# Kernel optimization log

Measured on AMD Instinct MI355X. Metric: run time of the kernel, lower is better.

Reference implementation:

```python
import jax
import jax.numpy as jnp
from jax import lax

D_MODEL = 1024
BATCH = 16
SEQ = 256
DEPTH = 4
DEC_BATCH = 2
DEC_SEQ = 1024
PAST_LEN = 512

GRID_W = 64
N_AB = (DEPTH + 1) // 2
N_C = DEPTH // 2
D_FF = 4 * D_MODEL
EPS = 1e-6
ROPE_BASE = 10000.0
Q_BLOCK = 128
H_A = 4
DK_A = D_MODEL // 16
DV_A = D_MODEL // 8
GK_RANK = 16
GATE_NORM = 16.0
GLA_CHUNK = 64
H_B = 8
KV_B = 2
G_B = H_B // KV_B
D_B = 64
WINDOW = 128
WIN_BLOCK = 128
AB_SPLITS = (H_A * DK_A, H_A * DK_A, H_A * DV_A, H_A * DV_A, 2 * GK_RANK, H_B * D_B, KV_B * D_B, KV_B * D_B)
AB_IN = 2 * H_A * DK_A + 2 * H_A * DV_A + 2 * GK_RANK + H_B * D_B + 2 * KV_B * D_B
MIX_AB = H_A * DV_A + H_B * D_B
H_C = 16
NOPE_C = 64
ROPE_C = 32
V_C = 64
Q_LORA = 384
KV_LORA = 256
DOWN_C = Q_LORA + KV_LORA + ROPE_C


def rmsnorm(x, g):
    xf = x.astype(jnp.float32)
    y = xf * lax.rsqrt(jnp.mean(xf * xf, axis=-1, keepdims=True) + EPS)
    return (y * g.astype(jnp.float32)).astype(x.dtype)


def split_last(x, sizes):
    out, o = [], 0
    for s in sizes:
        out.append(x[..., o:o + s])
        o += s
    return out


def rope_2d(x, rows, cols):
    hd = x.shape[-1]
    nf = hd // 4
    inv = ROPE_BASE ** (-jnp.arange(nf, dtype=jnp.float32) / nf)
    ang = jnp.stack([rows[:, None] * inv, cols[:, None] * inv], axis=1)
    ang = ang.reshape((ang.shape[0],) + (1,) * (x.ndim - 3) + (2, nf))
    cos, sin = jnp.cos(ang), jnp.sin(ang)
    xr = x.astype(jnp.float32).reshape(x.shape[:-1] + (2, 2, nf))
    x1, x2 = xr[..., 0, :], xr[..., 1, :]
    out = jnp.stack([x1 * cos - x2 * sin, x1 * sin + x2 * cos], axis=-2)
    return out.reshape(x.shape).astype(x.dtype)


def adaln(cvec, w_mod, b_mod):
    m = jax.nn.silu(cvec) @ w_mod + b_mod
    m = m.reshape(cvec.shape[0], 1, 6, D_MODEL)
    return [m[:, :, i] for i in range(6)]


def pre(x, g, shift, scale):
    return rmsnorm(x, g) * (1 + scale) + shift


def post(x, out, g, gate):
    return x + gate * rmsnorm(out, g)


def sq_relu_mlp(h, w1, w2):
    return jnp.square(jax.nn.relu(h @ w1)) @ w2


def gla_chunked(q, k, v, g, s0):
    B, L, H, _ = q.shape
    dv = v.shape[-1]
    nc = L // GLA_CHUNK

    def chunks(a):
        return a.astype(jnp.float32).reshape(B, nc, GLA_CHUNK, H, a.shape[-1]).transpose(1, 0, 3, 2, 4)

    causal = jnp.tril(jnp.ones((GLA_CHUNK, GLA_CHUNK), dtype=bool))

    def step(s, inp):
        qc, kc, vc, gc = inp
        b = jnp.cumsum(gc, axis=2)
        o_inter = jnp.einsum('bhtd,bhde->bhte', qc * jnp.exp(b), s)
        diff = b[:, :, :, None, :] - b[:, :, None, :, :]
        decay = jnp.exp(jnp.where(causal[:, :, None], diff, -jnp.inf))
        att = jnp.einsum('bhtsd,bhsd->bhts', qc[:, :, :, None, :] * decay, kc)
        o_intra = jnp.einsum('bhts,bhse->bhte', att, vc)
        b_last = b[:, :, -1:, :]
        s_new = jnp.exp(b_last[:, :, 0, :])[..., None] * s + jnp.einsum('bhsd,bhse->bhde', kc * jnp.exp(b_last - b), vc)
        return s_new, o_inter + o_intra

    s_fin, o = lax.scan(step, s0.astype(jnp.float32), (chunks(q), chunks(k), chunks(v), chunks(g)))
    o = o.transpose(1, 0, 3, 2, 4).reshape(B, L, H, dv)
    return o, s_fin


def dense_attn(q, k, v, scale, sink=None):
    B, Lq, KV, G, d = q.shape
    nb = Lq // Q_BLOCK
    qb = q.reshape(B, nb, Q_BLOCK, KV, G, d).transpose(1, 0, 2, 3, 4, 5)

    def block(qblk):
        s = jnp.einsum('bqkgd,bskd->bkgqs', qblk, k).astype(jnp.float32) * scale
        if sink is not None:
            sk = jnp.broadcast_to(sink.astype(jnp.float32).reshape(1, KV, G, 1, 1), s.shape[:-1] + (1,))
            p = jax.nn.softmax(jnp.concatenate([sk, s], axis=-1), axis=-1)[..., 1:]
        else:
            p = jax.nn.softmax(s, axis=-1)
        return jnp.einsum('bkgqs,bskd->bqkgd', p.astype(v.dtype), v)

    o = lax.map(block, qb)
    return o.transpose(1, 0, 2, 3, 4, 5).reshape(B, Lq, KV, G, v.shape[-1])


def banded_attn(q, k, v, k_ctx, v_ctx, scale, sink):
    B, L, KV, G, d = q.shape
    W = WIN_BLOCK
    nb = L // W
    Lc = k_ctx.shape[1]
    qb = q.reshape(B, nb, W, KV, G, d)

    def band(a):
        ap = jnp.pad(a, ((0, 0), (W, W), (0, 0), (0, 0))).reshape(B, nb + 2, W, KV, a.shape[-1])
        return jnp.concatenate([ap[:, :-2], ap[:, 1:-1], ap[:, 2:]], axis=2)

    kb, vb = band(k), band(v)
    qi = jnp.arange(L).reshape(nb, W)
    ki = jnp.arange(nb)[:, None] * W - W + jnp.arange(3 * W)[None, :]
    mask = (ki[:, None, :] >= 0) & (ki[:, None, :] < L) & (jnp.abs(qi[:, :, None] - ki[:, None, :]) <= WINDOW)
    s_loc = jnp.einsum('bnqkgd,bnskd->bnkgqs', qb, kb).astype(jnp.float32) * scale
    s_loc = jnp.where(mask[None, :, None, None], s_loc, -jnp.inf)
    s_ctx = jnp.einsum('bnqkgd,bckd->bnkgqc', qb, k_ctx).astype(jnp.float32) * scale
    s_sink = jnp.broadcast_to(sink.astype(jnp.float32).reshape(1, 1, KV, G, 1, 1), s_ctx.shape[:-1] + (1,))
    p = jax.nn.softmax(jnp.concatenate([s_sink, s_ctx, s_loc], axis=-1), axis=-1)
    p_ctx = p[..., 1:1 + Lc].astype(v.dtype)
    p_loc = p[..., 1 + Lc:].astype(v.dtype)
    o = jnp.einsum('bnkgqc,bckd->bnqkgd', p_ctx, v_ctx) + jnp.einsum('bnkgqs,bnskd->bnqkgd', p_loc, vb)
    return o.reshape(B, L, KV, G, v.shape[-1])


def mixer_ab(h, w_in, w_gk_f, b_gk_f, w_gk_b, b_gk_b, g_gla, sink, w_out, ctx=None, pos=None):
    B, L, _ = h.shape
    q_a, k_a, v_a, g_a, gk_lo, q_b, k_b, v_b = split_last(h @ w_in, AB_SPLITS)
    q_a = q_a.reshape(B, L, H_A, DK_A) * (DK_A ** -0.5)
    k_a = k_a.reshape(B, L, H_A, DK_A)
    v_a = v_a.reshape(B, L, H_A, DV_A)

    def log_decay(lo, w, b):
        return (jax.nn.log_sigmoid((lo @ w + b).astype(jnp.float32)) / GATE_NORM).reshape(B, L, H_A, DK_A)

    ld_f = log_decay(gk_lo[..., :GK_RANK], w_gk_f, b_gk_f)
    ld_b = log_decay(gk_lo[..., GK_RANK:], w_gk_b, b_gk_b)
    if ctx is None:
        s0_f = jnp.zeros((B, H_A, DK_A, DV_A), jnp.float32)
        s0_b = jnp.zeros((B, H_A, DK_A, DV_A), jnp.float32)
    else:
        s0_f, s0_b, k_ctx, v_ctx = ctx
    rev = lambda a: jnp.flip(a, axis=1)
    o_fwd, s_fwd = gla_chunked(q_a, k_a, v_a, ld_f, s0_f)
    o_bwd, s_bwd = gla_chunked(rev(q_a), rev(k_a), rev(v_a), rev(ld_b), s0_b)
    o_gla = (o_fwd + rev(o_bwd)).astype(h.dtype)
    o_gla = rmsnorm(o_gla, g_gla) * jax.nn.silu(g_a.reshape(B, L, H_A, DV_A))

    q_b = q_b.reshape(B, L, H_B, D_B)
    k_b = k_b.reshape(B, L, KV_B, D_B)
    v_b = v_b.reshape(B, L, KV_B, D_B)
    scale = D_B ** -0.5
    sink_g = sink.reshape(KV_B, G_B)
    if ctx is None:
        o_swa = dense_attn(q_b.reshape(B, L, KV_B, G_B, D_B), k_b, v_b, scale, sink_g)
        new = (s_fwd.astype(h.dtype), s_bwd.astype(h.dtype), k_b, v_b)
    else:
        rows, cols = pos
        q_b = rope_2d(q_b, rows, cols)
        k_b = rope_2d(k_b, rows, cols)
        o_swa = banded_attn(q_b.reshape(B, L, KV_B, G_B, D_B), k_b, v_b, k_ctx, v_ctx, scale, sink_g)
        new = None
    out = jnp.concatenate([o_gla.reshape(B, L, H_A * DV_A), o_swa.reshape(B, L, H_B * D_B)], axis=-1) @ w_out
    return out, new


def mla_expand(c_kv, k_rope, w_ukv):
    B, L, _ = c_kv.shape
    kv = (c_kv @ w_ukv).reshape(B, L, H_C, NOPE_C + V_C)
    k = jnp.concatenate([kv[..., :NOPE_C], jnp.broadcast_to(k_rope[:, :, None, :], (B, L, H_C, ROPE_C))], axis=-1)
    return k, kv[..., NOPE_C:]


def mixer_c(h, w_down, g_q, g_kv, w_uq, w_ukv, w_o, ctx=None, pos=None):
    B, L, _ = h.shape
    c_q, c_kv, k_rope = split_last(h @ w_down, (Q_LORA, KV_LORA, ROPE_C))
    q = (rmsnorm(c_q, g_q) @ w_uq).reshape(B, L, H_C, NOPE_C + ROPE_C)
    c_kv = rmsnorm(c_kv, g_kv)
    if ctx is None:
        k, v = mla_expand(c_kv, k_rope, w_ukv)
        new = (c_kv, k_rope)
    else:
        rows, cols = pos
        q = jnp.concatenate([q[..., :NOPE_C], rope_2d(q[..., NOPE_C:], rows, cols)], axis=-1)
        k, v = mla_expand(c_kv, rope_2d(k_rope, rows, cols), w_ukv)
        ckv_ctx, kr_ctx = ctx
        k_c, v_c = mla_expand(ckv_ctx, kr_ctx, w_ukv)
        k = jnp.concatenate([k_c, k], axis=1)
        v = jnp.concatenate([v_c, v], axis=1)
        new = None
    o = dense_attn(q[:, :, :, None, :], k, v, (NOPE_C + ROPE_C) ** -0.5)
    return o.reshape(B, L, H_C * V_C) @ w_o, new


def setup_inputs(seed: int = 0) -> dict:
    key = jax.random.key(seed)
    ks = jax.random.split(key, 32)

    def nrm(k, shape, scale):
        return jax.random.normal(k, shape, jnp.float32) * scale

    return {
        'x_prompt': nrm(ks[0], (BATCH, SEQ, D_MODEL), 1.0),
        'x_sample': nrm(ks[1], (DEC_BATCH, DEC_SEQ, D_MODEL), 1.0),
        'state_gla_fwd': nrm(ks[2], (DEC_BATCH, N_AB, H_A, DK_A, DV_A), 0.5),
        'state_gla_bwd': nrm(ks[3], (DEC_BATCH, N_AB, H_A, DK_A, DV_A), 0.5),
        'cache_swa_k': nrm(ks[4], (DEC_BATCH, N_AB, PAST_LEN, KV_B, D_B), 1.0),
        'cache_swa_v': nrm(ks[5], (DEC_BATCH, N_AB, PAST_LEN, KV_B, D_B), 1.0),
        'cache_mla_ckv': nrm(ks[6], (DEC_BATCH, N_C, PAST_LEN, KV_LORA), 1.0),
        'cache_mla_kr': nrm(ks[7], (DEC_BATCH, N_C, PAST_LEN, ROPE_C), 1.0),
        'c': nrm(ks[8], (DEC_BATCH, D_MODEL), 1.0),
        'c_ctx': nrm(ks[9], (D_MODEL,), 1.0),
        'w_mod': nrm(ks[10], (DEPTH, D_MODEL, 6 * D_MODEL), 0.5 * D_MODEL ** -0.5),
        'b_mod': nrm(ks[11], (DEPTH, 6 * D_MODEL), 0.02),
        'g_norm': 1.0 + nrm(ks[12], (DEPTH, 4, D_MODEL), 0.05),
        'w_ff1': nrm(ks[13], (DEPTH, D_MODEL, D_FF), D_MODEL ** -0.5),
        'w_ff2': nrm(ks[14], (DEPTH, D_FF, D_MODEL), D_FF ** -0.5),
        'w_in_ab': nrm(ks[15], (N_AB, D_MODEL, AB_IN), D_MODEL ** -0.5),
        'w_gk_f': nrm(ks[16], (N_AB, GK_RANK, H_A * DK_A), GK_RANK ** -0.5),
# ... rest of the reference not shown
```

## Files before the change

### kernel.hip

```cpp
#include <hip/hip_runtime.h>
#include <hip/hip_cooperative_groups.h>
#include <cstdio>
#include <cstdint>
namespace cg = cooperative_groups;

#ifndef MK_ONE_LAUNCH
#define MK_ONE_LAUNCH 1
#endif

#define LAS __attribute__((address_space(3)))
#define GAS __attribute__((address_space(1)))
typedef unsigned short bf16_t;
typedef short bf16x8 __attribute__((ext_vector_type(8)));
typedef float f32x4 __attribute__((ext_vector_type(4)));
typedef float f32x2 __attribute__((ext_vector_type(2)));
typedef unsigned u32x4 __attribute__((ext_vector_type(4)));
typedef unsigned u32x2 __attribute__((ext_vector_type(2)));

constexpr int D = 1024, TP = 4096, TS = 2048, T = TP + TS, FF = 4096;
constexpr int NPROJ = 2336, NPROJ_PAD = 2560, NDOWN = 672, NDOWN_PAD = 768;
constexpr int C_QA = 0, C_KA = 256, C_VA = 512, C_GA = 1024, C_LO = 1536, C_QB = 1568, C_KB = 2080, C_VB = 2208;
constexpr float EPS = 1e-6f;
constexpr int NTHREADS = 512, NWAVES = 8;
constexpr int LDS_BYTES = 147456;
// ... 281 lines not shown
#pragma unroll
                for (int q = 0; q < 16; ++q) s += red[(q * 3 + g) * 128 + jj];
                MOD[((size_t)l * 3 + g) * 6144 + jb * 128 + jj] = s + (a.in[11] + cx.z)[(size_t)l * 6144 + jb * 128 + jj]; }
            __syncthreads();
        }
    }
    __syncthreads();
    {
        LAS float* scr = (LAS float*)(lds + wave * 16384);
        const int gw = bid * NWAVES + wave, NGW = G * NWAVES;
        int mi = 0, base = 0;
        MatDesc m = get_mat(a, cx, 0);
        int g = gw;
        while (mi < 20 && g - base >= m.items) { base += m.items; ++mi; if (mi < 20) m = get_mat(a, cx, mi); }
        float wv[32];
        if (mi < 20) transpose_load(m.W, m.N, g - base, lane, wv);
        while (mi < 20) {
            const MatDesc mc = m; const int itc = g - base;
            g += NGW;
            while (mi < 20 && g - base >= m.items) { base += m.items; ++mi; if (mi < 20) m = get_mat(a, cx, mi); }
            float wn[32];
            if (mi < 20) transpose_load(m.W, m.N, g - base, lane, wn);
            transpose_finish(mc.N, mc.WT, mc.npad, mc.ksub, scr, itc, lane, wv);
#pragma unroll
            for (int i = 0; i < 32; ++i) wv[i] = wn[i];
        }
    }
    {
        const size_t gt = (size_t)bid * NTHREADS + tid, NGT = (size_t)G * NTHREADS;
        for (int i = 0; i < 2; ++i) {
            u32x4* z1 = (u32x4*)((bf16_t*)(ws + WS_WIN) + (size_t)i * NPROJ_PAD * D + (size_t)NPROJ * D);
            for (size_t x = gt; x < (size_t)(NPROJ_PAD - NPROJ) * D / 8; x += NGT) z1[x] = (u32x4){0u, 0u, 0u, 0u};
            for (int ks = 0; ks < 2; ++ks) {
                u32x4* z2 = (u32x4*)((bf16_t*)(ws + WS_WDOWN) + (size_t)i * NDOWN_PAD * D + (size_t)ks * NDOWN_PAD * (D / 2) + (size_t)NDOWN * (D / 2));
                for (size_t x = gt; x < (size_t)(NDOWN_PAD - NDOWN) * (D / 2) / 8; x += NGT) z2[x] = (u32x4){0u, 0u, 0u, 0u}; }
        }
        f32x2* tab64 = (f32x2*)(ws + WS_TAB); f32x2* tab32 = tab64 + 64 * 16;
        for (size_t x = gt; x < 64 * 16; x += NGT) { const int pos = (int)x >> 4, f = (int)x & 15; const float inv = powf(10000.f, -(float)f / 16.f); const float ang = (float)pos * inv; tab64[x] = (f32x2){cosf(ang), sinf(ang)}; }
        for (size_t x = gt; x < 64 * 8; x += NGT) { const int pos = (int)x >> 3, f = (int)x & 7; const float inv = powf(10000.f, -(float)f / 8.f); const float ang = (float)pos * inv; tab32[x] = (f32x2){cosf(ang), sinf(ang)}; }
        bf16_t* csk = (bf16_t*)(ws + WS_CSK); bf16_t* csv = (bf16_t*)(ws + WS_CSV);
        for (size_t x = gt; x < (size_t)2 * 2 * 512 * 128 / 4; x += NGT) {
            const size_t e = x * 4; const int b = (int)(e / (2 * 65536)), i = (int)(e / 65536) & 1; const size_t r = e % 65536;
            const size_t d = ((size_t)(i * 2 + b)) * 65536 + r;
            const f32x4 k = *(const f32x4*)((a.in[4] + cx.z) + e), v = *(const f32x4*)((a.in[5] + cx.z) + e);
            *(u32x2*)(csk + d) = (u32x2){pk2(k[0], k[1]), pk2(k[2], k[3])};
            *(u32x2*)(csv + d) = (u32x2){pk2(v[0], v[1]), pk2(v[2], v[3])};
        }
    }
}

__device__ __forceinline__ int mod_group(int r) { return r < TP ? 0 : 1 + ((r - TP) >> 10); }

__device__ __forceinline__ void pre_rows(const Args& a, const Ctx& cx, int l) {
    const int lane = cx.tid & 63, gw = cx.bid * NWAVES + (cx.tid >> 6), NGW = cx.G * NWAVES;
    const float* MOD = (const float*)(cx.ws + WS_MOD) + (size_t)l * 3 * 6144;
    const float* gA = (a.in[12] + cx.z) + (size_t)l * 4 * D;
    bf16_t* H = (bf16_t*)(cx.ws + WS_H);
    for (int r = gw; r < T; r += NGW) {
        const float* xr = (r < TP) ? (a.in[0] + cx.z) + (size_t)r * D : (a.in[1] + cx.z) + (size_t)(r - TP) * D;
        const float* m = MOD + (size_t)mod_group(r) * 6144;
        f32x4 v[4]; float s = 0.f;
#pragma unroll
        for (int j = 0; j < 4; ++j) { v[j] = *(const f32x4*)(xr + lane * 4 + 256 * j); s += v[j][0] * v[j][0] + v[j][1] * v[j][1] + v[j][2] * v[j][2] + v[j][3] * v[j][3]; }
        f32x4 vg[4], vsh[4], vsc[4];
#pragma unroll
        for (int j = 0; j < 4; ++j) { const int c = lane * 4 + 256 * j; vg[j] = *(const f32x4*)(gA + c); vsh[j] = *(const f32x4*)(m + c); vsc[j] = *(const f32x4*)(m + D + c); }
        const float rstd = rsqrtf(wave_sum(s) * (1.f / D) + EPS);
#pragma unroll
        for (int j = 0; j < 4; ++j) { const int c = lane * 4 + 256 * j;
            const f32x4 g = vg[j], sh = vsh[j], scl = vsc[j];
            const f32x4 h = v[j] * rstd * g * (scl + 1.f) + sh;
            *(u32x2*)(H + (size_t)r * D + c) = (u32x2){pk2(h[0], h[1]), pk2(h[2], h[3])}; }
    }
}

__device__ __forceinline__ void post_rows(const Args& a, const Ctx& cx, bool x_from_input, const float* gate_base  , const float* gB,
                                          bool has_next, const float* gC, const float* shift_base, const float* scale_base, bool dry) {
    constexpr int RB = 3;
    const int lane = cx.tid & 63, gw = cx.bid * NWAVES + (cx.tid >> 6), NGW = cx.G * NWAVES;
    const bf16_t* OUT = (const bf16_t*)(cx.ws + WS_OUT);
    bf16_t* H = dry ? (bf16_t*)(cx.ws + WS_U + 24 * MiB) : (bf16_t*)(cx.ws + WS_H);
    float* xout = dry ? (float*)(cx.ws + WS_U) : cx.out;
    for (int rb = gw * RB; rb < T; rb += NGW * RB) {
        f32x4 o[RB][4], x[RB][4]; float s[RB], s2[RB]; size_t mg[RB];
        const size_t mg0 = (size_t)mod_group(rb < T ? rb : T - 1) * 6144;
        f32x4 vgB[4], vgt[4];
#pragma unroll
        for (int j = 0; j < 4; ++j) { const int c = lane * 4 + 256 * j; vgB[j] = *(const f32x4*)(gB + c); vgt[j] = *(const f32x4*)(gate_base + mg0 + c); }
#pragma unroll
        for (int q = 0; q < RB; ++q) { const int r = (rb + q < T) ? rb + q : T - 1;
            const float* xr = x_from_input ? ((r < TP) ? (a.in[0] + cx.z) + (size_t)r * D : (a.in[1] + cx.z) + (size_t)(r - TP) * D) : cx.out + (size_t)r * D;
            mg[q] = (size_t)mod_group(r) * 6144;
#pragma unroll
            for (int j = 0; j < 4; ++j) { const int c = lane * 4 + 256 * j;
                { const u32x2 p0 = *(const u32x2*)(OUT + (size_t)r * D + c), p1 = *(const u32x2*)(OUT + OUT_SPLIT + (size_t)r * D + c);
                  o[q][j] = (f32x4){bflo(p0.x) + bflo(p1.x), bfhi(p0.x) + bfhi(p1.x), bflo(p0.y) + bflo(p1.y), bfhi(p0.y) + bfhi(p1.y)}; }
                x[q][j] = *(const f32x4*)(xr + c); } }
#pragma unroll
        for (int q = 0; q < RB; ++q) { float t = 0.f;
#pragma unroll
            for (int j = 0; j < 4; ++j) t += o[q][j][0] * o[q][j][0] + o[q][j][1] * o[q][j][1] + o[q][j][2] * o[q][j][2] + o[q][j][3] * o[q][j][3];
            s[q] = t; }
#pragma unroll
        for (int off = 1; off < 64; off <<= 1) {
#pragma unroll
            for (int q = 0; q < RB; ++q) s[q] += __shfl_xor(s[q], off); }
#pragma unroll
        for (int q = 0; q < RB; ++q) { const int r = rb + q; const float rstd = rsqrtf(s[q] * (1.f / D) + EPS); float t = 0.f;
            const bool same = (mg[q] == mg0);
#pragma unroll
            for (int j = 0; j < 4; ++j) { const int c = lane * 4 + 256 * j;
                const f32x4 gt = same ? vgt[j] : *(const f32x4*)(gate_base + mg[q] + c);
                x[q][j] = x[q][j] + gt * (o[q][j] * rstd * vgB[j]);
                if (r < T) *(f32x4*)(xout + (size_t)r * D + c) = x[q][j];
                t += x[q][j][0] * x[q][j][0] + x[q][j][1] * x[q][j][1] + x[q][j][2] * x[q][j][2] + x[q][j][3] * x[q][j][3]; }
            s2[q] = t; }
        if (has_next) {
            f32x4 vgC[4], vsh[4], vsc[4];
#pragma unroll
            for (int j = 0; j < 4; ++j) { const int c = lane * 4 + 256 * j; vgC[j] = *(const f32x4*)(gC + c); vsh[j] = *(const f32x4*)(shift_base + mg0 + c); vsc[j] = *(const f32x4*)(scale_base + mg0 + c); }
#pragma unroll
            for (int off = 1; off < 64; off <<= 1) {
#pragma unroll
                for (int q = 0; q < RB; ++q) s2[q] += __shfl_xor(s2[q], off); }
#pragma unroll
// ... 68 lines not shown
                    KR[(size_t)r * 32 + lane] = (bf16_t)f2bf(v);
                }
            }
        }
    }
}

struct KSeg { const bf16_t* K; int kstride; const bf16_t* K2; const bf16_t* V; int vstride; int k_lo, k_hi; int flags  ; };
struct AttnArgs { const bf16_t* Q; int qstride; int qpos0; int qrope  ; int nseg; KSeg seg0, seg1;
                  float m0, l0, scale; bf16_t* O; int ostride; const f32x2* tab64; };

__device__ __forceinline__ u32x4 rope8l(const u32x4 own, const u32x4 partner, int p, const LAS f32x2* tab) {
    float a[8], b[8], o[8]; unpack8(own, a); unpack8(partner, b);
#pragma unroll
    for (int e = 0; e < 8; ++e) { const f32x2 cs = tab[e]; o[e] = p ? (b[e] * cs[1] + a[e] * cs[0]) : (a[e] * cs[0] - b[e] * cs[1]); }
    return pack8(o);
}
__device__ __forceinline__ u32x4 rope8(const u32x4 own, const u32x4 partner, int p, const f32x2* tab) {
    float a[8], b[8], o[8]; unpack8(own, a); unpack8(partner, b);
#pragma unroll
    for (int e = 0; e < 8; ++e) { const f32x2 cs = tab[e]; o[e] = p ? (b[e] * cs[1] + a[e] * cs[0]) : (a[e] * cs[0] - b[e] * cs[1]); }
    return pack8(o);
}

template <int DQK, int QG>
__device__ __forceinline__ void attn_unit(LAS unsigned char* lds, const AttnArgs& A, const int tid) {
    constexpr int KT = 64;
    constexpr int QS = DQK + 8, VS = KT + 8, NCH = DQK / 8, NKS = DQK / 32, KCH = KT * NCH, KPT = (KCH + NTHREADS - 1) / NTHREADS, VPT = KT / 64, NT = KT / 16, NQ = 128 * QG;
    LAS bf16_t* Qs = (LAS bf16_t*)lds;
    LAS bf16_t* Ks = Qs + NQ * QS;
    LAS bf16_t* VT = Ks + 2 * KT * QS;
    LAS f32x2* TB = (LAS f32x2*)(VT + 2 * 64 * VS);
    const int lane = tid & 63, w = tid >> 6, fr = lane & 15, fq = lane >> 4;
    const int n0 = (A.seg0.k_hi - A.seg0.k_lo) / KT, n1 = (A.nseg > 1) ? ((A.seg1.k_hi - A.seg1.k_lo) / KT) : 0, ntiles = n0 + n1;
    int kkey[KPT], kch[KPT];
#pragma unroll
    for (int i = 0; i < KPT; ++i) { const int c = tid + i * NTHREADS; kkey[i] = c / NCH; kch[i] = c % NCH; }
    const int vkey = tid & 63, vch = tid >> 6;
    u32x4 kr[KPT], kp[KPT], vr[VPT]; int pf_kt = 0, pf_rope = 0, pf_mask = 0;
#define ATT_PREFETCH(j) do { const bool s0_ = (j) < n0; const KSeg S = s0_ ? A.seg0 : A.seg1; const int kt = s0_ ? (A.seg0.k_lo + KT * (j)) : (A.seg1.k_lo + KT * ((j) - n0)); \
        _Pragma("unroll") for (int i = 0; i < KPT; ++i) if (tid + i * NTHREADS < KCH) { const int d0 = kch[i] * 8; \
            if (DQK == 96 && kch[i] >= 8) kr[i] = *(const u32x4*)(S.K2 + (size_t)(kt + kkey[i]) * 32 + (d0 - 64)); \
            else { const bf16_t* src = S.K + (size_t)(kt + kkey[i]) * S.kstride; kr[i] = *(const u32x4*)(src + d0); if (DQK == 64 && (S.flags & 1)) kp[i] = *(const u32x4*)(src + (d0 ^ 16)); } } \
        _Pragma("unroll") for (int i = 0; i < VPT; ++i) vr[i] = *(const u32x4*)(S.V + (size_t)(kt + vkey + 64 * i) * S.vstride + vch * 8); \
        pf_kt = kt; pf_rope = S.flags & 1; pf_mask = S.flags & 2; } while (0)
#define ATT_WRITE(buf) do { LAS bf16_t* Kb = Ks + (buf) * KT * QS; LAS bf16_t* Vb = VT + (buf) * 64 * VS; \
        _Pragma("unroll") for (int i = 0; i < KPT; ++i) if (tid + i * NTHREADS < KCH) { u32x4 v = kr[i]; \
            if (DQK == 64 && pf_rope) { const int t = pf_kt + kkey[i], ch = kch[i], half = ch >> 2, p = (ch >> 1) & 1, f0 = (ch & 1) * 8, pos = half ? (t & 63) : (t >> 6); v = rope8l(v, kp[i], p, TB + pos * 16 + f0); } \
            *(LAS u32x4*)(Kb + kkey[i] * QS + kch[i] * 8) = v; } \
        _Pragma("unroll") for (int i = 0; i < VPT; ++i) { LAS bf16_t* dst = Vb + (vch * 8) * VS + vkey + 64 * i; const u32x4 v = vr[i]; \
          dst[0 * VS] = (bf16_t)(v.x & 0xffff); dst[1 * VS] = (bf16_t)(v.x >> 16); dst[2 * VS] = (bf16_t)(v.y & 0xffff); dst[3 * VS] = (bf16_t)(v.y >> 16); \
          dst[4 * VS] = (bf16_t)(v.z & 0xffff); dst[5 * VS] = (bf16_t)(v.z >> 16); dst[6 * VS] = (bf16_t)(v.w & 0xffff); dst[7 * VS] = (bf16_t)(v.w >> 16); } } while (0)
    ATT_PREFETCH(0);
    if (DQK == 64 && A.qrope == 1) { for (int x = tid; x < 64 * 16; x += NTHREADS) TB[x] = A.tab64[x]; }
    __syncthreads();
    for (int c = tid; c < NQ * NCH; c += NTHREADS) {
        const int qi = c / NCH, ch = c % NCH, d0 = ch * 8;
        const bf16_t* src = A.Q + (size_t)qi * A.qstride;
        u32x4 v = *(const u32x4*)(src + d0);
        const int t = A.qpos0 + qi;
        if (A.qrope == 1) { const int half = ch >> 2, p = (ch >> 1) & 1, f0 = (ch & 1) * 8, pos = half ? (t & 63) : (t >> 6);
            const u32x4 pv = *(const u32x4*)(src + (d0 ^ 16)); v = rope8(v, pv, p, A.tab64 + pos * 16 + f0); }
        else if (A.qrope == 2 && ch >= 8) { const int c2 = ch - 8, half = c2 >> 1, p = c2 & 1, pos = half ? (t & 63) : (t >> 6);
            const u32x4 pv = *(const u32x4*)(src + 64 + ((c2 ^ 1) * 8)); v = rope8(v, pv, p, A.tab64 + 64 * 16 + pos * 8); }
        *(LAS u32x4*)(Qs + qi * QS + d0) = v;
    }
    ATT_WRITE(0);
    int cur_kt = pf_kt, cur_mask = pf_mask;
    if (ntiles > 1) ATT_PREFETCH(1);
    __syncthreads();
    bf16x8 Qf[QG][NKS];
#pragma unroll
    for (int g = 0; g < QG; ++g)
#pragma unroll
        for (int ks = 0; ks < NKS; ++ks) Qf[g][ks] = *(const LAS bf16x8*)(Qs + (g * 128 + w * 16 + fr) * QS + ks * 32 + fq * 8);
    const float scl2 = A.scale * 1.4426950408889634f;
    float m[QG], l[QG];
    f32x4 Oa[QG][4];
#pragma unroll
    for (int g = 0; g < QG; ++g) { m[g] = (A.m0 > -1e29f) ? A.m0 * 1.4426950408889634f : A.m0; l[g] = (fq == 0) ? A.l0 : 0.f;
#pragma unroll
        for (int dt = 0; dt < 4; ++dt) Oa[g][dt] = (f32x4){0.f, 0.f, 0.f, 0.f}; }
    for (int j = 0; j < ntiles; ++j) {
        const LAS bf16_t* Kb = Ks + (j & 1) * KT * QS; const LAS bf16_t* Vb = VT + (j & 1) * 64 * VS;
        f32x4 st[QG][NT];
#pragma unroll
        for (int nt = 0; nt < NT; ++nt) {
#pragma unroll
            for (int g = 0; g < QG; ++g) st[g][nt] = (f32x4){0.f, 0.f, 0.f, 0.f};
#pragma unroll
            for (int ks = 0; ks < NKS; ++ks) { const bf16x8 kf = *(const LAS bf16x8*)(Kb + (nt * 16 + fr) * QS + ks * 32 + fq * 8);
#pragma unroll
                for (int g = 0; g < QG; ++g) st[g][nt] = MFMA16(kf, Qf[g][ks], st[g][nt]); } }
        bf16x8 pf[QG][KT / 32];
#pragma unroll
        for (int g = 0; g < QG; ++g) {
            const int qp = A.qpos0 + g * 128 + w * 16 + fr;
            float mx = -1e30f;
#pragma unroll
            for (int nt = 0; nt < NT; ++nt)
#pragma unroll
                for (int jj = 0; jj < 4; ++jj) { float sc = st[g][nt][jj] * scl2;
                    if (cur_mask) { const int kpos = cur_kt + nt * 16 + fq * 4 + jj; const int dd = qp - kpos; if (dd > 128 || dd < -128) sc = -1e30f; }
                    st[g][nt][jj] = sc; mx = fmaxf(mx, sc); }
            mx = xor16_max(mx); mx = xor32_max(mx);
            const float mn = fmaxf(m[g], mx), alpha = __builtin_amdgcn_exp2f(m[g] - mn);
            float rs = 0.f;
#pragma unroll
            for (int nt = 0; nt < NT; ++nt)
#pragma unroll
                for (int jj = 0; jj < 4; ++jj) { const float pe = __builtin_amdgcn_exp2f(st[g][nt][jj] - mn); st[g][nt][jj] = pe; rs += pe; }
            l[g] = l[g] * alpha + rs; m[g] = mn;
#pragma unroll
            for (int dt = 0; dt < 4; ++dt) Oa[g][dt] = Oa[g][dt] * alpha;
#pragma unroll
            for (int kk = 0; kk < KT / 32; ++kk) {
                u32x4 pb; pb.x = cvtpk(st[g][2 * kk][0], st[g][2 * kk][1]); pb.y = cvtpk(st[g][2 * kk][2], st[g][2 * kk][3]); pb.z = cvtpk(st[g][2 * kk + 1][0], st[g][2 * kk + 1][1]); pb.w = cvtpk(st[g][2 * kk + 1][2], st[g][2 * kk + 1][3]);
                pf[g][kk] = __builtin_bit_cast(bf16x8, pb); }
        }
#pragma unroll
        for (int kk = 0; kk < KT / 32; ++kk)
#pragma unroll
            for (int dt = 0; dt < 4; ++dt) {
                const LAS bf16_t* vp = Vb + (dt * 16 + fr) * VS + 32 * kk + fq * 4;
                const u32x2 v0 = *(const LAS u32x2*)vp, v1 = *(const LAS u32x2*)(vp + 16);
                const u32x4 vv = {v0.x, v0.y, v1.x, v1.y};
#pragma unroll
                for (int g = 0; g < QG; ++g) Oa[g][dt] = MFMA16(__builtin_bit_cast(bf16x8, vv), pf[g][kk], Oa[g][dt]);
            }
        if (j + 1 < ntiles) { ATT_WRITE((j + 1) & 1); cur_kt = pf_kt; cur_mask = pf_mask; if (j + 2 < ntiles) ATT_PREFETCH(j + 2); }
        __syncthreads();
    }
#undef ATT_PREFETCH
#undef ATT_WRITE
#pragma unroll
    for (int g = 0; g < QG; ++g) {
        float lg = xor16_add(l[g]); lg = xor32_add(lg);
        const float inv = 1.f / lg;
        bf16_t* op = A.O + (size_t)(g * 128 + w * 16 + fr) * A.ostride + fq * 4;
#pragma unroll
        for (int dt = 0; dt < 4; ++dt) *(u32x2*)(op + dt * 16) = (u32x2){pk2(Oa[g][dt][0] * inv, Oa[g][dt][1] * inv), pk2(Oa[g][dt][2] * inv, Oa[g][dt][3] * inv)};
    }
}

__device__ __forceinline__ void swa_unit(const Args& a, const Ctx& cx, LAS unsigned char* lds, int i, int u) {
    const bf16_t* PROJ = (const bf16_t*)(cx.ws + WS_PROJ); bf16_t* MIX = (bf16_t*)(cx.ws + WS_MIX);
    AttnArgs A;
    A.tab64 = (const f32x2*)(cx.ws + WS_TAB);
    A.qstride = NPROJ_PAD; A.ostride = D; A.scale = 0.125f; A.l0 = 1.f;
    int npass, rowq, hq;
    if (u < 128) {
        const int b = u >> 6, qt = u & 7, row0 = TP + b * 1024, q0 = qt * 128; hq = (u >> 3) & 7; const int kv = hq >> 2;
        A.qpos0 = q0; A.qrope = 1; A.nseg = 2; npass = 1; rowq = row0 + q0;
        const bf16_t* csk = (const bf16_t*)(cx.ws + WS_CSK) + ((size_t)(i * 2 + b)) * 65536 + kv * 64;
        const bf16_t* csv = (const bf16_t*)(cx.ws + WS_CSV) + ((size_t)(i * 2 + b)) * 65536 + kv * 64;
        A.seg0 = KSeg{csk, 128, nullptr, csv, 128, 0, 512, 0};
        const int lo = q0 - 128 < 0 ? 0 : q0 - 128, hi = q0 + 256 > 1024 ? 1024 : q0 + 256;
        A.seg1 = KSeg{PROJ + (size_t)row0 * NPROJ_PAD + C_KB + kv * 64, NPROJ_PAD, nullptr, PROJ + (size_t)row0 * NPROJ_PAD + C_VB + kv * 64, NPROJ_PAD, lo, hi, 3};
    } else {
        const int v = u - 128, b = v >> 3, row0 = b * 256; hq = v & 7; const int kv = hq >> 2;
        A.qpos0 = 0; A.qrope = 0; A.nseg = 1; npass = 2; rowq = row0;
        A.seg0 = KSeg{PROJ + (size_t)row0 * NPROJ_PAD + C_KB + kv * 64, NPROJ_PAD, nullptr, PROJ + (size_t)row0 * NPROJ_PAD + C_VB + kv * 64, NPROJ_PAD, 0, 256, 0};
        A.seg1 = A.seg0;
    }
    A.m0 = (a.in[21] + cx.z)[i * 8 + hq];
    for (int ps = 0; ps < npass; ++ps) {
        A.Q = PROJ + (size_t)(rowq + ps * 128) * NPROJ_PAD + C_QB + hq * 64;
        A.O = MIX + (size_t)(rowq + ps * 128) * D + 512 + hq * 64;
        if (ps) A.qpos0 += 128;
        attn_unit<64, 1>(lds, A, cx.tid);
    }
}
// ... 73 lines not shown
}
__device__ __forceinline__ void gla_vt_store(LAS unsigned char* lds, const int tid, const u32x4 (&vv)[2]) {
    const int s = tid & 63, e0 = (tid >> 6) * 16;
    LAS bf16_t* VT = (LAS bf16_t*)(lds + GL_VT);
#pragma unroll
    for (int q = 0; q < 2; ++q) { const u32x4 v = vv[q]; LAS bf16_t* dst = VT + (e0 + q * 8) * 72 + s;
        dst[0 * 72] = (bf16_t)(v.x & 0xffff); dst[1 * 72] = (bf16_t)(v.x >> 16); dst[2 * 72] = (bf16_t)(v.y & 0xffff); dst[3 * 72] = (bf16_t)(v.y >> 16);
        dst[4 * 72] = (bf16_t)(v.z & 0xffff); dst[5 * 72] = (bf16_t)(v.z >> 16); dst[6 * 72] = (bf16_t)(v.w & 0xffff); dst[7 * 72] = (bf16_t)(v.w >> 16); }
}

__device__ __forceinline__ void gla_local_unit(const Args& a, const Ctx& cx, LAS unsigned char* lds, int i, int u) {
    const int cg_ = u >> 2, h = u & 3, tok0 = cg_ * 64, tid = cx.tid, lane = tid & 63, w = tid >> 6, fr = lane & 15, fq = lane >> 4;
    const bf16_t* PROJ = (const bf16_t*)(cx.ws + WS_PROJ);
    float* LOC = (float*)(cx.ws + WS_LOC); float* DEC = (float*)(cx.ws + WS_DEC);
    u32x4 vpre[2]; gla_vt_load(PROJ, tok0, h, tid, vpre);
    const u32x4 kpre = *(const u32x4*)(PROJ + (size_t)(tok0 + (tid >> 3)) * NPROJ_PAD + C_KA + h * 64 + (tid & 7) * 8);
    __syncthreads();
    gla_gates(a, cx, lds, i, tok0, h);
    LAS float* Gf = (LAS float*)(lds + GL_G); LAS float* Gb = Gf + 4096;
    LAS bf16_t* KTf = (LAS bf16_t*)(lds + GL_KF); LAS bf16_t* KTb = (LAS bf16_t*)(lds + GL_KB);
    LAS bf16_t* VT = (LAS bf16_t*)(lds + GL_VT);
    { const int s = tid >> 3, d0 = (tid & 7) * 8; const u32x4 kv = kpre;
      float k[8]; unpack8(kv, k);
#pragma unroll
      for (int e = 0; e < 8; ++e) { const int d = d0 + e;
          KTf[d * 72 + s] = (bf16_t)f2bf(k[e] * __expf(Gf[63 * 64 + d] - Gf[s * 64 + d]));
          KTb[d * 72 + s] = (bf16_t)f2bf(k[e] * __expf(Gb[d] - Gb[s * 64 + d])); } }
    gla_vt_store(lds, tid, vpre);
    if (tid < 128) { const int dir = tid >> 6, d = tid & 63; DEC[((size_t)(dir * 96 + cg_) * 4 + h) * 64 + d] = __expf(dir ? Gb[d] : Gf[63 * 64 + d]); }
    __syncthreads();
    const int dir = w >> 2, dtile = w & 3;
    const LAS bf16_t* KT = dir ? KTb : KTf;
    bf16x8 af[2];
#pragma unroll
    for (int ks = 0; ks < 2; ++ks) af[ks] = *(const LAS bf16x8*)(KT + (dtile * 16 + fr) * 72 + ks * 32 + fq * 8);
    float* dst = LOC + ((size_t)(dir * 96 + cg_) * 4 + h) * 8192;
#pragma unroll
    for (int et = 0; et < 8; ++et) { f32x4 acc = {0.f, 0.f, 0.f, 0.f};
#pragma unroll
        for (int ks = 0; ks < 2; ++ks) { const bf16x8 bfv = *(const LAS bf16x8*)(VT + (et * 16 + fr) * 72 + ks * 32 + fq * 8); acc = MFMA16(af[ks], bfv, acc); }
#pragma unroll
        for (int j = 0; j < 4; ++j) dst[(dtile * 16 + fq * 4 + j) * 128 + et * 16 + fr] = acc[j]; }
}

__device__ __forceinline__ void gla_out_unit(const Args& a, const Ctx& cx, LAS unsigned char* lds, int i, int u) {
    const int cg_ = u >> 2, h = u & 3, tok0 = cg_ * 64, tid = cx.tid, lane = tid & 63, w = tid >> 6, fr = lane & 15, fq = lane >> 4;
    const bf16_t* PROJ = (const bf16_t*)(cx.ws + WS_PROJ); bf16_t* MIX = (bf16_t*)(cx.ws + WS_MIX);
    const float* LOC = (const float*)(cx.ws + WS_LOC); const float* DEC = (const float*)(cx.ws + WS_DEC);
    u32x4 vpre[2]; gla_vt_load(PROJ, tok0, h, tid, vpre);
    const u32x4 qpre = *(const u32x4*)(PROJ + (size_t)(tok0 + (tid >> 3)) * NPROJ_PAD + C_QA + h * 64 + (tid & 7) * 8);
    const u32x4 kpre = *(const u32x4*)(PROJ + (size_t)(tok0 + (tid >> 3)) * NPROJ_PAD + C_KA + h * 64 + (tid & 7) * 8);
    const bf16_t* gpp = PROJ + (size_t)(tok0 + (tid >> 3)) * NPROJ_PAD + C_GA + h * 128 + (tid & 7) * 16;
    const u32x4 gpre0 = *(const u32x4*)gpp, gpre1 = *(const u32x4*)(gpp + 8);
    __syncthreads();
    gla_gates(a, cx, lds, i, tok0, h);
    LAS float* Gf = (LAS float*)(lds + GL_G); LAS float* Gb = Gf + 4096;
    const bool samp = cg_ >= 64;
    const int b = samp ? (cg_ - 64) >> 4 : cg_ >> 2, c = samp ? (cg_ - 64) & 15 : cg_ & 3, nc = samp ? 16 : 4, cbase = cg_ - c;
    {
        const int d = tid >> 3, e0 = (tid & 7) * 16;
        f32x4 Sf[4], Sb[4];
        if (samp) { const float* s0f = (a.in[2] + cx.z) + ((size_t)((b * 2 + i) * 4 + h)) * 8192 + d * 128 + e0; const float* s0b = (a.in[3] + cx.z) + ((size_t)((b * 2 + i) * 4 + h)) * 8192 + d * 128 + e0;
#pragma unroll
            for (int q = 0; q < 4; ++q) { Sf[q] = *(const f32x4*)(s0f + q * 4); Sb[q] = *(const f32x4*)(s0b + q * 4); } }
        else {
#pragma unroll
            for (int q = 0; q < 4; ++q) { Sf[q] = (f32x4){0.f, 0.f, 0.f, 0.f}; Sb[q] = Sf[q]; } }
        for (int j = 0; j < c; ++j) { const size_t ix = (size_t)(0 * 96 + cbase + j) * 4 + h; const float dec = DEC[ix * 64 + d]; const float* lp = LOC + ix * 8192 + d * 128 + e0;
#pragma unroll
            for (int q = 0; q < 4; ++q) Sf[q] = Sf[q] * dec + *(const f32x4*)(lp + q * 4); }
        for (int j = nc - 1; j > c; --j) { const size_t ix = (size_t)(1 * 96 + cbase + j) * 4 + h; const float dec = DEC[ix * 64 + d]; const float* lp = LOC + ix * 8192 + d * 128 + e0;
#pragma unroll
            for (int q = 0; q < 4; ++q) Sb[q] = Sb[q] * dec + *(const f32x4*)(lp + q * 4); }
        if (!samp) {
            if (c == nc - 1) { const size_t ix = (size_t)(0 * 96 + cg_) * 4 + h; const float dec = DEC[ix * 64 + d]; const float* lp = LOC + ix * 8192 + d * 128 + e0;
                float* o = cx.out + O_SF + ((size_t)((b * 2 + i) * 4 + h)) * 8192 + d * 128 + e0;
#pragma unroll
                for (int q = 0; q < 4; ++q) *(f32x4*)(o + q * 4) = Sf[q] * dec + *(const f32x4*)(lp + q * 4); }
            if (c == 0) { const size_t ix = (size_t)(1 * 96 + cg_) * 4 + h; const float dec = DEC[ix * 64 + d]; const float* lp = LOC + ix * 8192 + d * 128 + e0;
                float* o = cx.out + O_SB + ((size_t)((b * 2 + i) * 4 + h)) * 8192 + d * 128 + e0;
#pragma unroll
                for (int q = 0; q < 4; ++q) *(f32x4*)(o + q * 4) = Sb[q] * dec + *(const f32x4*)(lp + q * 4); }
        }
        LAS bf16_t* STf = (LAS bf16_t*)(lds + GL_STF); LAS bf16_t* STb = (LAS bf16_t*)(lds + GL_STB);
#pragma unroll
        for (int q = 0; q < 4; ++q)
#pragma unroll
            for (int e = 0; e < 4; ++e) { STf[(e0 + q * 4 + e) * 72 + d] = (bf16_t)f2bf(Sf[q][e]); STb[(e0 + q * 4 + e) * 72 + d] = (bf16_t)f2bf(Sb[q][e]); }
    }
    {
        const int t = tid >> 3, d0 = (tid & 7) * 8;
        const u32x4 qv = qpre, kv = kpre;
        float q[8], k[8], o1[8], o2[8], o3[8], o4[8]; unpack8(qv, q); unpack8(kv, k);
#pragma unroll
        for (int e = 0; e < 8; ++e) { const float gf = Gf[t * 64 + d0 + e], gb = Gb[t * 64 + d0 + e];
            o1[e] = q[e] * 0.125f * __expf(gf); o2[e] = k[e] * __expf(-gf); o3[e] = q[e] * 0.125f * __expf(gb); o4[e] = k[e] * __expf(-gb); }
        *(LAS u32x4*)((LAS bf16_t*)(lds + GL_QF) + t * 72 + d0) = pack8(o1);
        *(LAS u32x4*)((LAS bf16_t*)(lds + GL_KF) + t * 72 + d0) = pack8(o2);
        *(LAS u32x4*)((LAS bf16_t*)(lds + GL_QB) + t * 72 + d0) = pack8(o3);
        *(LAS u32x4*)((LAS bf16_t*)(lds + GL_KB) + t * 72 + d0) = pack8(o4);
    }
    gla_vt_store(lds, tid, vpre);
    __syncthreads();
    {
        const int dir = w >> 2, tt = w & 3;
        const LAS bf16_t* Qm = (const LAS bf16_t*)(lds + (dir ? GL_QB : GL_QF)); const LAS bf16_t* Km = (const LAS bf16_t*)(lds + (dir ? GL_KB : GL_KF));
        LAS bf16_t* AT = (LAS bf16_t*)(lds + (dir ? GL_AB : GL_AF));
        bf16x8 af[2];
#pragma unroll
        for (int ks = 0; ks < 2; ++ks) af[ks] = *(const LAS bf16x8*)(Qm + (tt * 16 + fr) * 72 + ks * 32 + fq * 8);
#pragma unroll
        for (int st = 0; st < 4; ++st) { f32x4 acc = {0.f, 0.f, 0.f, 0.f};
#pragma unroll
            for (int ks = 0; ks < 2; ++ks) { const bf16x8 bfv = *(const LAS bf16x8*)(Km + (st * 16 + fr) * 72 + ks * 32 + fq * 8); acc = MFMA16(af[ks], bfv, acc); }
#pragma unroll
            for (int j = 0; j < 4; ++j) { const int t = tt * 16 + fq * 4 + j, s = st * 16 + fr; const bool keep = dir ? (s >= t) : (s <= t);
                AT[t * 72 + s] = (bf16_t)f2bf(keep ? acc[j] : 0.f); } }
    }
    __syncthreads();
    {
        const int tt = w & 3, eg = w >> 2;
        LAS float* OS = (LAS float*)(lds + GL_G);
        const LAS bf16_t* VT = (const LAS bf16_t*)(lds + GL_VT);
        bf16x8 a1[2], a2[2], a3[2], a4[2];
#pragma unroll
        for (int ks = 0; ks < 2; ++ks) { const int off = (tt * 16 + fr) * 72 + ks * 32 + fq * 8;
            a1[ks] = *(const LAS bf16x8*)((const LAS bf16_t*)(lds + GL_QF) + off); a2[ks] = *(const LAS bf16x8*)((const LAS bf16_t*)(lds + GL_AF) + off);
            a3[ks] = *(const LAS bf16x8*)((const LAS bf16_t*)(lds + GL_QB) + off); a4[ks] = *(const LAS bf16x8*)((const LAS bf16_t*)(lds + GL_AB) + off); }
        f32x4 accs[4];
#pragma unroll
        for (int q = 0; q < 4; ++q) { const int et = eg * 4 + q; f32x4 acc = {0.f, 0.f, 0.f, 0.f};
#pragma unroll
            for (int ks = 0; ks < 2; ++ks) { const int off = (et * 16 + fr) * 72 + ks * 32 + fq * 8;
                const bf16x8 b1 = *(const LAS bf16x8*)((const LAS bf16_t*)(lds + GL_STF) + off), b2 = *(const LAS bf16x8*)(VT + off), b3 = *(const LAS bf16x8*)((const LAS bf16_t*)(lds + GL_STB) + off);
                acc = MFMA16(a1[ks], b1, acc); acc = MFMA16(a2[ks], b2, acc); acc = MFMA16(a3[ks], b3, acc); acc = MFMA16(a4[ks], b2, acc); }
            accs[q] = acc; }
#pragma unroll
        for (int q = 0; q < 4; ++q)
#pragma unroll
            for (int j = 0; j < 4; ++j) OS[(tt * 16 + fq * 4 + j) * 128 + (eg * 4 + q) * 16 + fr] = accs[q][j];
    }
    __syncthreads();
    {
        const int t = tid >> 3, e0 = (tid & 7) * 16;
        const LAS float* OS = (const LAS float*)(lds + GL_G);
        float o[16]; float ss = 0.f;
#pragma unroll
        for (int e = 0; e < 16; ++e) { o[e] = OS[t * 128 + e0 + e]; ss += o[e] * o[e]; }
        ss += __shfl_xor(ss, 1); ss += __shfl_xor(ss, 2); ss += __shfl_xor(ss, 4);
        const float rstd = rsqrtf(ss * (1.f / 128.f) + EPS);
        const float* gg = (a.in[20] + cx.z) + i * 128 + e0;
        float gt[16]; unpack8(gpre0, gt); unpack8(gpre1, gt + 8);
#pragma unroll
        for (int e = 0; e < 16; ++e) o[e] = o[e] * rstd * gg[e] * silu_f(gt[e]);
        bf16_t* op = MIX + (size_t)(tok0 + t) * D + h * 128 + e0;
        *(u32x4*)op = pack8(o); *(u32x4*)(op + 8) = pack8(o + 8);
    }
}


#define XB_TMO      128
#define XB_XCNT(j)  (256  + 64 * (j))
#define XB_XSUB(j)  (1280 + 64 * (j))
#define XB_XGEN(j)  (2304 + 64 * (j))
#define XB_TOP      3328
#define XB_TOPGEN   3392
#define XCD_BAR_WORDS 3456
#define XB_SPIN_CAP (1u << 18)
__device__ __forceinline__ unsigned xb_ld(unsigned* p)              { return __hip_atomic_load(p, __ATOMIC_RELAXED, __HIP_MEMORY_SCOPE_AGENT); }
__device__ __forceinline__ unsigned xb_add(unsigned* p, unsigned v) { return __hip_atomic_fetch_add(p, v, __ATOMIC_RELAXED, __HIP_MEMORY_SCOPE_AGENT); }
__device__ __forceinline__ unsigned xb_xcc_id() { return (unsigned)__builtin_amdgcn_s_getreg((3 << 11) | 20) & 0xFu; }
#define XB_SPIN(cond, bar) do { unsigned _sp = 0; while (cond) { __builtin_amdgcn_s_sleep(1); \
    if ((++_sp & 255u) == 0u) { if (xb_ld(&(bar)[XB_TMO])) break; if (_sp > XB_SPIN_CAP) { atomicAdd(&(bar)[XB_TMO], 1u); break; } } } } while (0)
struct XcdBarrier { unsigned* bar; unsigned x; volatile LAS unsigned* st; };
__device__ __forceinline__ XcdBarrier xcd_barrier_post(unsigned* bar, volatile LAS unsigned* st, const int tid) {
    XcdBarrier b; b.bar = bar; b.x = xb_xcc_id(); b.st = st;
    if (tid == 0) (void)xb_add(&bar[XB_XCNT(b.x)], 1u);
    return b;
}
__device__ __forceinline__ void xcd_barrier_complete(unsigned* bar, unsigned x, unsigned& nloc, unsigned& nx) {
    const unsigned G = gridDim.x * gridDim.y * gridDim.z;
    unsigned sum, cnt, mine, sp = 0u;
    for (;;) {
        sum = 0u; cnt = 0u; mine = 0u;
#pragma unroll
        for (unsigned j = 0; j < 16; ++j) { const unsigned c = xb_ld(&bar[XB_XCNT(j)]); sum += c; cnt += (c > 0u) ? 1u : 0u; mine = (j == x) ? c : mine; }
        if (sum == G) break;
        __builtin_amdgcn_s_sleep(1);
        if ((++sp & 255u) == 0u) { if (xb_ld(&bar[XB_TMO])) break; if (sp > XB_SPIN_CAP) { atomicAdd(&bar[XB_TMO], 1u); break; } }
    }
    nloc = mine > 0u ? mine : 1u; nx = cnt > 0u ? cnt : 1u;
}
__device__ __forceinline__ void xcd_barrier(const XcdBarrier& b, const int tid) {
    asm volatile("s_waitcnt vmcnt(0)" ::: "memory");
    __syncthreads();
    if (tid == 0) {
        unsigned* bar = b.bar;
        __builtin_amdgcn_s_waitcnt(0);
        unsigned nloc = b.st[0], nx = b.st[1];
        if (nloc == 0u) { xcd_barrier_complete(bar, b.x, nloc, nx); b.st[0] = nloc; b.st[1] = nx; }
        const unsigned old = xb_add(&bar[XB_XSUB(b.x)], 1u);
        const unsigned gen = old / nloc;
        if (old + 1u == (gen + 1u) * nloc) {
            __builtin_amdgcn_fence(__ATOMIC_RELEASE, "agent");
            asm volatile("s_waitcnt vmcnt(0)" ::: "memory");
            const unsigned og = xb_add(&bar[XB_TOP], 1u);
            const unsigned tg = og / nx;
// ... 166 lines not shown
```

Baseline: 1.374 ms.

## Batch pre-norm rows, prefetch attention Q/rope and GLA final-state operands

```diff
diff --git a/kernel.hip b/kernel.hip
--- a/kernel.hip
+++ b/kernel.hip
@@ -357,25 +357,35 @@
 __device__ __forceinline__ int mod_group(int r) { return r < TP ? 0 : 1 + ((r - TP) >> 10); }
 
 __device__ __forceinline__ void pre_rows(const Args& a, const Ctx& cx, int l) {
+    constexpr int RB = 3;
     const int lane = cx.tid & 63, gw = cx.bid * NWAVES + (cx.tid >> 6), NGW = cx.G * NWAVES;
     const float* MOD = (const float*)(cx.ws + WS_MOD) + (size_t)l * 3 * 6144;
     const float* gA = (a.in[12] + cx.z) + (size_t)l * 4 * D;
     bf16_t* H = (bf16_t*)(cx.ws + WS_H);
-    for (int r = gw; r < T; r += NGW) {
-        const float* xr = (r < TP) ? (a.in[0] + cx.z) + (size_t)r * D : (a.in[1] + cx.z) + (size_t)(r - TP) * D;
-        const float* m = MOD + (size_t)mod_group(r) * 6144;
-        f32x4 v[4]; float s = 0.f;
-#pragma unroll
-        for (int j = 0; j < 4; ++j) { v[j] = *(const f32x4*)(xr + lane * 4 + 256 * j); s += v[j][0] * v[j][0] + v[j][1] * v[j][1] + v[j][2] * v[j][2] + v[j][3] * v[j][3]; }
-        f32x4 vg[4], vsh[4], vsc[4];
-#pragma unroll
-        for (int j = 0; j < 4; ++j) { const int c = lane * 4 + 256 * j; vg[j] = *(const f32x4*)(gA + c); vsh[j] = *(const f32x4*)(m + c); vsc[j] = *(const f32x4*)(m + D + c); }
-        const float rstd = rsqrtf(wave_sum(s) * (1.f / D) + EPS);
-#pragma unroll
-        for (int j = 0; j < 4; ++j) { const int c = lane * 4 + 256 * j;
-            const f32x4 g = vg[j], sh = vsh[j], scl = vsc[j];
-            const f32x4 h = v[j] * rstd * g * (scl + 1.f) + sh;
-            *(u32x2*)(H + (size_t)r * D + c) = (u32x2){pk2(h[0], h[1]), pk2(h[2], h[3])}; }
+    for (int rb = gw * RB; rb < T; rb += NGW * RB) {
+        f32x4 v[RB][4], vg[4]; float s[RB];
+#pragma unroll
+        for (int j = 0; j < 4; ++j) vg[j] = *(const f32x4*)(gA + lane * 4 + 256 * j);
+#pragma unroll
+        for (int q = 0; q < RB; ++q) { const int r = (rb + q < T) ? rb + q : T - 1;
+            const float* xr = (r < TP) ? (a.in[0] + cx.z) + (size_t)r * D : (a.in[1] + cx.z) + (size_t)(r - TP) * D;
+            float t = 0.f;
+#pragma unroll
+            for (int j = 0; j < 4; ++j) { v[q][j] = *(const f32x4*)(xr + lane * 4 + 256 * j); t += v[q][j][0] * v[q][j][0] + v[q][j][1] * v[q][j][1] + v[q][j][2] * v[q][j][2] + v[q][j][3] * v[q][j][3]; }
+            s[q] = t; }
+#pragma unroll
+        for (int off = 1; off < 64; off <<= 1) {
+#pragma unroll
+            for (int q = 0; q < RB; ++q) s[q] += __shfl_xor(s[q], off); }
+#pragma unroll
+        for (int q = 0; q < RB; ++q) { const int r = rb + q; if (r >= T) continue;
+            const float rstd = rsqrtf(s[q] * (1.f / D) + EPS);
+            const float* m = MOD + (size_t)mod_group(r) * 6144;
+#pragma unroll
+            for (int j = 0; j < 4; ++j) { const int c = lane * 4 + 256 * j;
+                const f32x4 sh = *(const f32x4*)(m + c), scl = *(const f32x4*)(m + D + c);
+                const f32x4 h = v[q][j] * rstd * vg[j] * (scl + 1.f) + sh;
+                *(u32x2*)(H + (size_t)r * D + c) = (u32x2){pk2(h[0], h[1]), pk2(h[2], h[3])}; } }
     }
 }
 
@@ -550,18 +560,25 @@
           dst[0 * VS] = (bf16_t)(v.x & 0xffff); dst[1 * VS] = (bf16_t)(v.x >> 16); dst[2 * VS] = (bf16_t)(v.y & 0xffff); dst[3 * VS] = (bf16_t)(v.y >> 16); \
           dst[4 * VS] = (bf16_t)(v.z & 0xffff); dst[5 * VS] = (bf16_t)(v.z >> 16); dst[6 * VS] = (bf16_t)(v.w & 0xffff); dst[7 * VS] = (bf16_t)(v.w >> 16); } } while (0)
     ATT_PREFETCH(0);
-    if (DQK == 64 && A.qrope == 1) { for (int x = tid; x < 64 * 16; x += NTHREADS) TB[x] = A.tab64[x]; }
-    __syncthreads();
-    for (int c = tid; c < NQ * NCH; c += NTHREADS) {
-        const int qi = c / NCH, ch = c % NCH, d0 = ch * 8;
-        const bf16_t* src = A.Q + (size_t)qi * A.qstride;
-        u32x4 v = *(const u32x4*)(src + d0);
-        const int t = A.qpos0 + qi;
-        if (A.qrope == 1) { const int half = ch >> 2, p = (ch >> 1) & 1, f0 = (ch & 1) * 8, pos = half ? (t & 63) : (t >> 6);
-            const u32x4 pv = *(const u32x4*)(src + (d0 ^ 16)); v = rope8(v, pv, p, A.tab64 + pos * 16 + f0); }
-        else if (A.qrope == 2 && ch >= 8) { const int c2 = ch - 8, half = c2 >> 1, p = c2 & 1, pos = half ? (t & 63) : (t >> 6);
-            const u32x4 pv = *(const u32x4*)(src + 64 + ((c2 ^ 1) * 8)); v = rope8(v, pv, p, A.tab64 + 64 * 16 + pos * 8); }
-        *(LAS u32x4*)(Qs + qi * QS + d0) = v;
+    if (A.qrope) { for (int x = tid; x < 64 * 24; x += NTHREADS) TB[x] = A.tab64[x]; }
+    __syncthreads();
+    if constexpr (QG > 1) {
+        for (int c = tid; c < NQ * NCH; c += NTHREADS) { const int qi = c / NCH, ch = c % NCH; *(LAS u32x4*)(Qs + qi * QS + ch * 8) = *(const u32x4*)(A.Q + (size_t)qi * A.qstride + ch * 8); }
+    } else {
+        constexpr int NQC = NQ * NCH / NTHREADS;
+        u32x4 qv[NQC], qw[NQC];
+#pragma unroll
+        for (int i = 0; i < NQC; ++i) { const int c = tid + i * NTHREADS, qi = c / NCH, ch = c % NCH, d0 = ch * 8;
+            const bf16_t* src = A.Q + (size_t)qi * A.qstride;
+            qv[i] = *(const u32x4*)(src + d0);
+            if (QG == 1 && A.qrope == 1) qw[i] = *(const u32x4*)(src + (d0 ^ 16));
+            else if (QG == 1 && A.qrope == 2 && ch >= 8) qw[i] = *(const u32x4*)(src + 64 + (((ch - 8) ^ 1) * 8)); }
+#pragma unroll
+        for (int i = 0; i < NQC; ++i) { const int c = tid + i * NTHREADS, qi = c / NCH, ch = c % NCH, d0 = ch * 8, t = A.qpos0 + qi;
+            u32x4 v = qv[i];
+            if (QG == 1 && A.qrope == 1) { const int half = ch >> 2, p = (ch >> 1) & 1, f0 = (ch & 1) * 8, pos = half ? (t & 63) : (t >> 6); v = rope8l(v, qw[i], p, TB + pos * 16 + f0); }
+            else if (QG == 1 && A.qrope == 2 && ch >= 8) { const int c2 = ch - 8, half = c2 >> 1, p = c2 & 1, pos = half ? (t & 63) : (t >> 6); v = rope8l(v, qw[i], p, TB + 64 * 16 + pos * 8); }
+            *(LAS u32x4*)(Qs + qi * QS + d0) = v; }
     }
     ATT_WRITE(0);
     int cur_kt = pf_kt, cur_mask = pf_mask;
@@ -590,6 +607,7 @@
             for (int ks = 0; ks < NKS; ++ks) { const bf16x8 kf = *(const LAS bf16x8*)(Kb + (nt * 16 + fr) * QS + ks * 32 + fq * 8);
 #pragma unroll
                 for (int g = 0; g < QG; ++g) st[g][nt] = MFMA16(kf, Qf[g][ks], st[g][nt]); } }
+        if (QG > 1) __builtin_amdgcn_sched_barrier(0);
         bf16x8 pf[QG][KT / 32];
 #pragma unroll
         for (int g = 0; g < QG; ++g) {
@@ -616,6 +634,7 @@
                 u32x4 pb; pb.x = cvtpk(st[g][2 * kk][0], st[g][2 * kk][1]); pb.y = cvtpk(st[g][2 * kk][2], st[g][2 * kk][3]); pb.z = cvtpk(st[g][2 * kk + 1][0], st[g][2 * kk + 1][1]); pb.w = cvtpk(st[g][2 * kk + 1][2], st[g][2 * kk + 1][3]);
                 pf[g][kk] = __builtin_bit_cast(bf16x8, pb); }
         }
+        if (QG > 1) __builtin_amdgcn_sched_barrier(0);
 #pragma unroll
         for (int kk = 0; kk < KT / 32; ++kk)
 #pragma unroll
@@ -795,6 +814,15 @@
     const u32x4 kpre = *(const u32x4*)(PROJ + (size_t)(tok0 + (tid >> 3)) * NPROJ_PAD + C_KA + h * 64 + (tid & 7) * 8);
     const bf16_t* gpp = PROJ + (size_t)(tok0 + (tid >> 3)) * NPROJ_PAD + C_GA + h * 128 + (tid & 7) * 16;
     const u32x4 gpre0 = *(const u32x4*)gpp, gpre1 = *(const u32x4*)(gpp + 8);
+    f32x4 ggp[4];
+    { const float* ggq = (a.in[20] + cx.z) + i * 128 + (tid & 7) * 16;
+#pragma unroll
+      for (int q = 0; q < 4; ++q) ggp[q] = *(const f32x4*)(ggq + q * 4); }
+    const bool fin_f = (cg_ < 64) && ((cg_ & 3) == 3), fin_b = (cg_ < 64) && ((cg_ & 3) == 0);
+    f32x4 finl[4]; float find = 0.f;
+    if (fin_f || fin_b) { const size_t ix = (size_t)((fin_f ? 0 : 1) * 96 + cg_) * 4 + h; find = DEC[ix * 64 + (tid >> 3)]; const float* lp = LOC + ix * 8192 + (tid >> 3) * 128 + (tid & 7) * 16;
+#pragma unroll
+        for (int q = 0; q < 4; ++q) finl[q] = *(const f32x4*)(lp + q * 4); }
     __syncthreads();
     gla_gates(a, cx, lds, i, tok0, h);
     LAS float* Gf = (LAS float*)(lds + GL_G); LAS float* Gb = Gf + 4096;
@@ -815,16 +843,12 @@
         for (int j = nc - 1; j > c; --j) { const size_t ix = (size_t)(1 * 96 + cbase + j) * 4 + h; const float dec = DEC[ix * 64 + d]; const float* lp = LOC + ix * 8192 + d * 128 + e0;
 #pragma unroll
             for (int q = 0; q < 4; ++q) Sb[q] = Sb[q] * dec + *(const f32x4*)(lp + q * 4); }
-        if (!samp) {
-            if (c == nc - 1) { const size_t ix = (size_t)(0 * 96 + cg_) * 4 + h; const float dec = DEC[ix * 64 + d]; const float* lp = LOC + ix * 8192 + d * 128 + e0;
-                float* o = cx.out + O_SF + ((size_t)((b * 2 + i) * 4 + h)) * 8192 + d * 128 + e0;
-#pragma unroll
-                for (int q = 0; q < 4; ++q) *(f32x4*)(o + q * 4) = Sf[q] * dec + *(const f32x4*)(lp + q * 4); }
-            if (c == 0) { const size_t ix = (size_t)(1 * 96 + cg_) * 4 + h; const float dec = DEC[ix * 64 + d]; const float* lp = LOC + ix * 8192 + d * 128 + e0;
-                float* o = cx.out + O_SB + ((size_t)((b * 2 + i) * 4 + h)) * 8192 + d * 128 + e0;
-#pragma unroll
-                for (int q = 0; q < 4; ++q) *(f32x4*)(o + q * 4) = Sb[q] * dec + *(const f32x4*)(lp + q * 4); }
-        }
+        if (fin_f) { float* o = cx.out + O_SF + ((size_t)((b * 2 + i) * 4 + h)) * 8192 + d * 128 + e0;
+#pragma unroll
+            for (int q = 0; q < 4; ++q) *(f32x4*)(o + q * 4) = Sf[q] * find + finl[q]; }
+        if (fin_b) { float* o = cx.out + O_SB + ((size_t)((b * 2 + i) * 4 + h)) * 8192 + d * 128 + e0;
+#pragma unroll
+            for (int q = 0; q < 4; ++q) *(f32x4*)(o + q * 4) = Sb[q] * find + finl[q]; }
         LAS bf16_t* STf = (LAS bf16_t*)(lds + GL_STF); LAS bf16_t* STb = (LAS bf16_t*)(lds + GL_STB);
 #pragma unroll
         for (int q = 0; q < 4; ++q)
@@ -892,10 +916,9 @@
         for (int e = 0; e < 16; ++e) { o[e] = OS[t * 128 + e0 + e]; ss += o[e] * o[e]; }
         ss += __shfl_xor(ss, 1); ss += __shfl_xor(ss, 2); ss += __shfl_xor(ss, 4);
         const float rstd = rsqrtf(ss * (1.f / 128.f) + EPS);
-        const float* gg = (a.in[20] + cx.z) + i * 128 + e0;
         float gt[16]; unpack8(gpre0, gt); unpack8(gpre1, gt + 8);
 #pragma unroll
-        for (int e = 0; e < 16; ++e) o[e] = o[e] * rstd * gg[e] * silu_f(gt[e]);
+        for (int e = 0; e < 16; ++e) o[e] = o[e] * rstd * ggp[e >> 2][e & 3] * silu_f(gt[e]);
         bf16_t* op = MIX + (size_t)(tok0 + t) * D + h * 128 + e0;
         *(u32x4*)op = pack8(o); *(u32x4*)(op + 8) = pack8(o + 8);
     }
```

After: 1.372 ms. Within noise of the previous version (-0.2%).
